# Optimization experiments

Hardware: AMD Instinct MI355X
Metric: run time of the kernel (lower is better)

The kernel has to match this reference:

```python
import jax, jax.numpy as jnp
from jax import lax
import numpy as np


D_MODEL = 1024
BATCH = 16
SEQ = 2048
DEPTH = 1

CHUNK = 64
Q_BLOCK = 128
MLA_HEADS = 8
QK_NOPE_DIM = 64
QK_ROPE_DIM = 32
V_HEAD_DIM = 64
Q_LORA_RANK = 256
KV_LORA_RANK = 128
ATTN_WIDTH = MLA_HEADS * V_HEAD_DIM
CONV_WIDTH = D_MODEL - ATTN_WIDTH
CONV_GROUPS = 8
SHORT_CONV_K = 3
D_FF = 2816
FFN_CONV_K = 3
ROPE_THETA = 10000.0
RMS_EPS = 1e-6
LN_EPS = 1e-5
DEEPNORM_ALPHA = (2.0 * DEPTH) ** 0.25
DEEPNORM_BETA = (8.0 * DEPTH) ** -0.25
IN_PROJ_WIDTH = Q_LORA_RANK + KV_LORA_RANK + QK_ROPE_DIM + 3 * CONV_WIDTH


def layer_norm(x, g=None, b=None):
    xf = x.astype(jnp.float32)
    mu = jnp.mean(xf, axis=-1, keepdims=True)
    var = jnp.mean(jnp.square(xf - mu), axis=-1, keepdims=True)
    y = (xf - mu) * lax.rsqrt(var + LN_EPS)
    if g is not None:
        y = y * g.astype(jnp.float32) + b.astype(jnp.float32)
    return y.astype(x.dtype)


def rms_norm(x, g):
    xf = x.astype(jnp.float32)
    y = xf * lax.rsqrt(jnp.mean(jnp.square(xf), axis=-1, keepdims=True) + RMS_EPS)
    return (y * g.astype(jnp.float32)).astype(x.dtype)


def group_rms_norm(y, n_groups, g):
    B, S, W = y.shape
    yf = y.reshape(B, S, n_groups, W // n_groups).astype(jnp.float32)
    yf = yf * lax.rsqrt(jnp.mean(jnp.square(yf), axis=-1, keepdims=True) + RMS_EPS)
    return (yf.reshape(B, S, W) * g.astype(jnp.float32)).astype(y.dtype)


def rope_cos_sin(positions, dim, dtype):
    inv_freq = ROPE_THETA ** (-jnp.arange(0, dim, 2, dtype=jnp.float32) / dim)
    ang = positions.astype(jnp.float32)[..., None] * inv_freq
    return jnp.cos(ang).astype(dtype), jnp.sin(ang).astype(dtype)


def apply_rope(x, cos, sin):
    x1, x2 = jnp.split(x, 2, axis=-1)
    return jnp.concatenate([x1 * cos - x2 * sin, x2 * cos + x1 * sin], axis=-1)


def causal_dwconv(u, w, b):
    K = w.shape[0]
    S = u.shape[1]
    up = jnp.pad(u, ((0, 0), (K - 1, 0), (0, 0)))
    y = b
    for k in range(K):
        y = y + w[k] * up[:, k:k + S]
    return y


def chunk_causal_mla_attention(q_nope, q_rope, k_nope, k_rope, v):
    B, S, H, _ = q_nope.shape
    nb = S // Q_BLOCK
    scale = (QK_NOPE_DIM + QK_ROPE_DIM) ** -0.5
    key_chunk = jnp.arange(S) // CHUNK

    def to_blocks(t):
        return t.reshape((B, nb, Q_BLOCK) + t.shape[2:]).swapaxes(0, 1)

    def block(args):
        qn, qr, bi = args
        s = (jnp.einsum('bqhd,bkhd->bhqk', qn, k_nope)
             + jnp.einsum('bqhr,bkr->bhqk', qr, k_rope)).astype(jnp.float32) * scale
        q_chunk = (bi * Q_BLOCK + jnp.arange(Q_BLOCK)) // CHUNK
        allowed = key_chunk[None, :] <= q_chunk[:, None]
        s = jnp.where(allowed[None, None], s, -1e30)
        p = jax.nn.softmax(s, axis=-1).astype(v.dtype)
        return jnp.einsum('bhqk,bkhd->bqhd', p, v)

    out = lax.map(block, (to_blocks(q_nope), to_blocks(q_rope), jnp.arange(nb)))
    return out.swapaxes(0, 1).reshape(B, S, H * V_HEAD_DIM)


def hybrid_mixer(h, cos, sin, w_in, q_norm_g, w_q_up, kv_norm_g, w_kv_up,
                 conv_w, conv_b, out_norm_g, w_out):
    B, S, _ = h.shape
    proj = h @ w_in
    splits = np.cumsum([Q_LORA_RANK, KV_LORA_RANK, QK_ROPE_DIM, CONV_WIDTH, CONV_WIDTH]).tolist()
    c_q, c_kv, k_rope_raw, gate_b, gate_c, conv_v = jnp.split(proj, splits, axis=-1)

    q = (rms_norm(c_q, q_norm_g) @ w_q_up).reshape(B, S, MLA_HEADS, QK_NOPE_DIM + QK_ROPE_DIM)
    q_nope, q_rope = q[..., :QK_NOPE_DIM], q[..., QK_NOPE_DIM:]
    q_rope = apply_rope(q_rope, cos[:, :, None, :], sin[:, :, None, :])
    kv = (rms_norm(c_kv, kv_norm_g) @ w_kv_up).reshape(B, S, MLA_HEADS, QK_NOPE_DIM + V_HEAD_DIM)
    k_nope, v = kv[..., :QK_NOPE_DIM], kv[..., QK_NOPE_DIM:]
    k_rope = apply_rope(k_rope_raw, cos, sin)
    y_attn = chunk_causal_mla_attention(q_nope, q_rope, k_nope, k_rope, v)

    y_conv = gate_b * causal_dwconv(gate_c * conv_v, conv_w, conv_b)

    y = jnp.concatenate([group_rms_norm(y_attn, MLA_HEADS, out_norm_g[:ATTN_WIDTH]),
                         group_rms_norm(y_conv, CONV_GROUPS, out_norm_g[ATTN_WIDTH:])], axis=-1)
    return y @ w_out


def conv_ffn(h, w_up, ffn_conv_w, ffn_conv_b, w_down):
    u = causal_dwconv(h @ w_up, ffn_conv_w, ffn_conv_b)
    g, val = jnp.split(u, 2, axis=-1)
    return (jax.nn.silu(g) * val) @ w_down


def setup_inputs(seed: int = 0) -> dict:
    key = jax.random.key(seed)
    ks = jax.random.split(key, 24)
    L, D = DEPTH, D_MODEL

    def nrm(k, shape, scale):
        return jax.random.normal(k, shape, jnp.float32) * scale

    def gain(k, shape):
        return 1.0 + 0.02 * jax.random.normal(k, shape, jnp.float32)

    offsets = jax.random.randint(ks[2], (BATCH,), 0, 4096, dtype=jnp.int32)
    positions = offsets[:, None] + jnp.arange(SEQ, dtype=jnp.int32)[None, :]
    return {
        'x': nrm(ks[0], (BATCH, SEQ, D), 1.0),
        'c': nrm(ks[1], (BATCH, D), 1.0),
        'positions': positions,
        'w_ada': nrm(ks[3], (L, D, 6 * D), D ** -0.5),
        'b_ada': nrm(ks[4], (L, 6 * D), 0.02),
        'w_in': nrm(ks[5], (L, D, IN_PROJ_WIDTH), D ** -0.5),
        'q_norm_g': gain(ks[6], (L, Q_LORA_RANK)),
        'w_q_up': nrm(ks[7], (L, Q_LORA_RANK, MLA_HEADS * (QK_NOPE_DIM + QK_ROPE_DIM)), Q_LORA_RANK ** -0.5),
        'kv_norm_g': gain(ks[8], (L, KV_LORA_RANK)),
        'w_kv_up': nrm(ks[9], (L, KV_LORA_RANK, MLA_HEADS * (QK_NOPE_DIM + V_HEAD_DIM)), KV_LORA_RANK ** -0.5),
        'conv_w': nrm(ks[10], (L, SHORT_CONV_K, CONV_WIDTH), SHORT_CONV_K ** -0.5),
        'conv_b': nrm(ks[11], (L, CONV_WIDTH), 0.02),
        'out_norm_g': gain(ks[12], (L, D)),
        'w_out': nrm(ks[13], (L, D, D), D ** -0.5 * DEEPNORM_BETA),
        'ln1_g': gain(ks[14], (L, D)),
        'ln1_b': nrm(ks[15], (L, D), 0.02),
        'w_up': nrm(ks[16], (L, D, 2 * D_FF), D ** -0.5),
        'ffn_conv_w': nrm(ks[17], (L, FFN_CONV_K, 2 * D_FF), FFN_CONV_K ** -0.5),
        'ffn_conv_b': nrm(ks[18], (L, 2 * D_FF), 0.02),
        'w_down': nrm(ks[19], (L, D_FF, D), D_FF ** -0.5 * DEEPNORM_BETA),
        'ln2_g': gain(ks[20], (L, D)),
        'ln2_b': nrm(ks[21], (L, D), 0.02),
    }


def reference(x, c, positions, w_ada, b_ada, w_in, q_norm_g, w_q_up, kv_norm_g, w_kv_up,
              conv_w, conv_b, out_norm_g, w_out, ln1_g, ln1_b, w_up, ffn_conv_w, ffn_conv_b,
              w_down, ln2_g, ln2_b):
    cos, sin = rope_cos_sin(positions, QK_ROPE_DIM, x.dtype)
    c_act = jax.nn.silu(c)
    for l in range(DEPTH):
        mod = c_act @ w_ada[l] + b_ada[l]
        shift_m, scale_m, gate_m, shift_f, scale_f, gate_f = [m[:, None, :] for m in jnp.split(mod, 6, axis=-1)]
        h = layer_norm(x) * (1.0 + scale_m) + shift_m
        mix = hybrid_mixer(h, cos, sin, w_in[l], q_norm_g[l], w_q_up[l], kv_norm_g[l], w_kv_up[l],
                           conv_w[l], conv_b[l], out_norm_g[l], w_out[l])
        x = layer_norm(DEEPNORM_ALPHA * x + gate_m * mix, ln1_g[l], ln1_b[l])
        h = layer_norm(x) * (1.0 + scale_f) + shift_f
        ff = conv_ffn(h, w_up[l], ffn_conv_w[l], ffn_conv_b[l], w_down[l])
        x = layer_norm(DEEPNORM_ALPHA * x + gate_f * ff, ln2_g[l], ln2_b[l])
    return x
```

## Files before the change

kernel.hip:

```cpp
#include <hip/hip_runtime.h>
#include <cstdio>
#include <cstdint>

#define LAS __attribute__((address_space(3)))
#define GAS __attribute__((address_space(1)))
typedef unsigned short bf16_t;
typedef short bf16x8 __attribute__((ext_vector_type(8)));
typedef short s16x4 __attribute__((ext_vector_type(4)));
typedef float f32x4 __attribute__((ext_vector_type(4)));
typedef float f32x2 __attribute__((ext_vector_type(2)));
typedef float f32x16 __attribute__((ext_vector_type(16)));
typedef unsigned u32x4 __attribute__((ext_vector_type(4)));
typedef unsigned u32x2 __attribute__((ext_vector_type(2)));
typedef GAS unsigned gu32;

#ifndef MK_N_LAUNCHES
#define MK_N_LAUNCHES 1
#endif

constexpr int D = 1024, NB = 16, SEQ = 2048, T = NB * SEQ, NH = 8, DFF = 2816, UPW = 2 * DFF;
constexpr int PW = 2048;
constexpr int QW = 768, INW = 1952;
constexpr float ALPHA = 1.189207115002721f;
constexpr float QSCALE = 0.10206207261596575f * 1.4426950408889634f;
// ... 209 lines not shown
                        u32x4 w; w.x = cvt_pk_bf16(v0[0], v0[1]); w.y = cvt_pk_bf16(v0[2], v0[3]); w.z = cvt_pk_bf16(v1[0], v1[1]); w.w = cvt_pk_bf16(v1[2], v1[3]);
                        *(u32x4*)(qcol + (size_t)t * QW + 8 * fq) = w;
                        if (m & 1) asm volatile("" ::: "memory"); }
            } else {
#pragma unroll
                for (int ai = 0; ai < 2; ++ai)
#pragma unroll
                    for (int m = 0; m < 4; ++m) { const int t = row0 + ai * HALF + m * 16;
                        const f32x4 sp = *(const f32x4*)(ssq + (size_t)t * 4);
                        const float f = rsqrtf(((sp[0] + sp[1]) + (sp[2] + sp[3])) * (1.f / 256.f) + 1e-6f) * QSCALE;
                        const f32x4 cs = *(const f32x4*)(rope + (size_t)t * 32 + 4 * fq), sn = *(const f32x4*)(rope + (size_t)t * 32 + 16 + 4 * fq);
                        const f32x4 a0 = acc[ai][bj][m][0], a1 = acc[ai][bj][m][1];
                        const f32x4 o1 = (a0 * cs - a1 * sn) * f, o2 = (a1 * cs + a0 * sn) * f;
                        u32x2 w1, w2; w1.x = cvt_pk_bf16(o1[0], o1[1]); w1.y = cvt_pk_bf16(o1[2], o1[3]); w2.x = cvt_pk_bf16(o2[0], o2[1]); w2.y = cvt_pk_bf16(o2[2], o2[3]);
                        *(u32x2*)(qcol + (size_t)t * QW + 4 * fq) = w1; *(u32x2*)(qcol + (size_t)t * QW + 16 + 4 * fq) = w2;
                        if (m & 1) asm volatile("" ::: "memory"); }
            } }
    }
};

struct EpiKV { static constexpr bool HAS_PREFETCH = false;
    bf16_t* KN; bf16_t* V; const float* ssq;
    __device__ __forceinline__ void operator()(const Acc& acc, const Unit& u, int wr, int wc, int fr, int fq) const {
        const int row0 = u.pm * BM + wr * 64 + fr; const int b = u.pm >> 3;
#pragma unroll
        for (int bj = 0; bj < 2; ++bj) { const int g = 8 * u.pn + 4 * bj + wc, head = g >> 2, part = g & 3;
            char* base = (part < 2) ? (char*)KN + (4 * part + fq) * 1024 + fr * 16 : (char*)V + (part - 2) * 4096 + fr * 64 + fq * 16;
            const int mstep = (part < 2) ? 256 : 1024;
            base += (size_t)(b * 8 + head) * 32 * 8192;
#pragma unroll
            for (int ai = 0; ai < 2; ++ai) { const int tile = (4 * u.pm + 2 * ai + wr) & 31;
#pragma unroll
                for (int m = 0; m < 4; ++m) { const int t = row0 + ai * HALF + m * 16;
                    const f32x4 sp = *(const f32x4*)(ssq + (size_t)t * 4);
                    const float f = rsqrtf(((sp[0] + sp[1]) + (sp[2] + sp[3])) * (1.f / 128.f) + 1e-6f);
                    const f32x4 v0 = acc[ai][bj][m][0] * f, v1 = acc[ai][bj][m][1] * f;
                    u32x4 w; w.x = cvt_pk_bf16(v0[0], v0[1]); w.y = cvt_pk_bf16(v0[2], v0[3]); w.z = cvt_pk_bf16(v1[0], v1[1]); w.w = cvt_pk_bf16(v1[2], v1[3]);
                    *(u32x4*)(base + (size_t)tile * 8192 + m * mstep) = w;
                    if (m & 1) asm volatile("" ::: "memory"); } } }
    }
};

template <int CTRL> __device__ __forceinline__ float dppf(float v) { return __builtin_bit_cast(float, __builtin_amdgcn_update_dpp(0, __builtin_bit_cast(int, v), CTRL, 0xf, 0xf, true)); }
template <int CTRL> __device__ __forceinline__ f32x4 dpp4(f32x4 v) { f32x4 r; r[0] = dppf<CTRL>(v[0]); r[1] = dppf<CTRL>(v[1]); r[2] = dppf<CTRL>(v[2]); r[3] = dppf<CTRL>(v[3]); return r; }

constexpr int CW_LDS = RING_BYTES + 1024;
struct EpiUp { static constexpr bool HAS_PREFETCH = true;
    bf16_t* ACT; float* E; const float* cw; const float* cb;
    __device__ __forceinline__ void prefetch(const Unit& u, int buf, LAS unsigned char* lds, int wid, int lane) const {
        if (wid < 4) { const float* base = (wid < 3) ? cw + (size_t)wid * UPW : cb;
            const float* src = base + 128 * u.pn + ((lane & 32) ? DFF : 0) + 4 * (lane & 31);
            __builtin_amdgcn_global_load_lds((const unsigned*)src, (LAS unsigned*)(lds + CW_LDS + buf * 4096 + wid * 1024), 16, 0, 0); }
    }
    __device__ __forceinline__ void run(const Acc& acc, const Unit& u, int wr, int wc, int fr, int fq, LAS unsigned char* lds, int buf) const {
        const int cl = 32 * wc + 8 * fq;
        const int cbase = 128 * u.pn + cl;
        const LAS float* wl = (const LAS float*)(lds + CW_LDS + buf * 4096) + cl;
        u32x2 res0[2][4];
#pragma unroll
        for (int n = 0; n < 2; ++n) { const int c0 = cbase + 4 * n;
            const f32x4 wg0 = *(const LAS f32x4*)(wl + 4 * n), wg1 = *(const LAS f32x4*)(wl + 256 + 4 * n), wg2 = *(const LAS f32x4*)(wl + 512 + 4 * n), bg = *(const LAS f32x4*)(wl + 768 + 4 * n);
            const f32x4 wv0 = *(const LAS f32x4*)(wl + 128 + 4 * n), wv1 = *(const LAS f32x4*)(wl + 384 + 4 * n), wv2 = *(const LAS f32x4*)(wl + 640 + 4 * n), bv = *(const LAS f32x4*)(wl + 896 + 4 * n);
#pragma unroll
            for (int ai = 0; ai < 2; ++ai) { f32x4 pg1 = {0.f, 0.f, 0.f, 0.f}, pg2 = pg1, pv1 = pg1, pv2 = pg1;
                const int blk = 4 * u.pm + 2 * ai + wr;
#pragma unroll
                for (int m = 0; m < 4; ++m) { const f32x4 gcur = acc[ai][0][m][n], vcur = acc[ai][1][m][n];
                    const f32x4 rg1 = dpp4<0x121>(gcur), rg2 = dpp4<0x122>(gcur), rv1 = dpp4<0x121>(vcur), rv2 = dpp4<0x122>(vcur);
                    const f32x4 g1 = (fr >= 1) ? rg1 : pg1, g2 = (fr >= 2) ? rg2 : pg2, v1 = (fr >= 1) ? rv1 : pv1, v2 = (fr >= 2) ? rv2 : pv2;
                    const f32x4 cg = bg + wg0 * g2 + wg1 * g1 + wg2 * gcur, cv = bv + wv0 * v2 + wv1 * v1 + wv2 * vcur;
                    f32x4 a; a[0] = silu_f(cg[0]) * cv[0]; a[1] = silu_f(cg[1]) * cv[1]; a[2] = silu_f(cg[2]) * cv[2]; a[3] = silu_f(cg[3]) * cv[3];
                    u32x2 w; w.x = cvt_pk_bf16(a[0], a[1]); w.y = cvt_pk_bf16(a[2], a[3]);
                    const int t = u.pm * BM + ai * HALF + wr * 64 + m * 16 + fr;
                    if (n == 0) res0[ai][m] = w;
                    else if (!(m == 0 && fr < 2)) { u32x4 o; o.x = res0[ai][m].x; o.y = res0[ai][m].y; o.z = w.x; o.w = w.y; *(u32x4*)(ACT + (size_t)t * DFF + cbase) = o; }
                    if (m == 0 && fr < 2) { float* e = E + ((size_t)blk * 4 + fr) * UPW + c0; *(f32x4*)e = gcur; *(f32x4*)(e + DFF) = vcur; }
                    if (m == 3 && fr >= 14) { float* e = E + ((size_t)blk * 4 + 2 + (fr - 14)) * UPW + c0; *(f32x4*)e = gcur; *(f32x4*)(e + DFF) = vcur; }
                    pg1 = rg1; pg2 = rg2; pv1 = rv1; pv2 = rv2; } } }
    }
};
}

namespace att {
constexpr int K_OFF = 0, KSLOT = 12288, V_OFF = 2 * KSLOT, VSLOT = 8192, WS_OFF = V_OFF + 2 * VSLOT, OST_OFF = WS_OFF + 8 * 256, LDS_END = OST_OFF + 8 * 4096;
static_assert(LDS_END <= RING_BYTES, "attention LDS");
__device__ __forceinline__ int crow(int r, int hi) { return (r & 3) + 8 * (r >> 2) + 4 * hi; }
typedef short v4i16_t __attribute__((ext_vector_type(4)));
__device__ __forceinline__ s16x4 vtr(const LAS unsigned char* p) { return __builtin_bit_cast(s16x4, __builtin_amdgcn_ds_read_tr16_b64_v4i16((LAS v4i16_t*)p)); }
__device__ __forceinline__ void glds(const char* src, LAS unsigned char* dst) { __builtin_amdgcn_global_load_lds((const unsigned*)src, (LAS unsigned*)dst, 16, 0, 0); }
#define ATT_WAIT_BAR() asm volatile("s_waitcnt vmcnt(0) lgkmcnt(0)\n\ts_barrier" ::: "memory")

__device__ __forceinline__ void attn_unit(int b, int h, int qb, const bf16_t* Q, const bf16_t* KN, const bf16_t* KR, const bf16_t* V, bf16_t* Y, const float* ong, LAS unsigned char* lds) {
    int tid = threadIdx.x; asm volatile("" : "+v"(tid));
    const int lane = tid & 63, r32 = lane & 31, hi = lane >> 5; const int wid = __builtin_amdgcn_readfirstlane(tid >> 6);
    const int NT = 4 * qb + 4, jmax = 4 * qb + (wid >> 1);
    const size_t bh = (size_t)(b * 8 + h);
    const char* kn_src = (const char*)KN + bh * 32 * 8192 + wid * 1024 + lane * 16;
    const char* v_src = (const char*)V + bh * 32 * 8192 + wid * 1024 + lane * 16;
    const char* kr_src = (const char*)KR + (size_t)b * 32 * 4096 + (wid & 3) * 1024 + lane * 16;
#define ATT_ISSUE(tile, slot) do { glds(kn_src + (size_t)(tile) * 8192, lds + K_OFF + (slot) * KSLOT + wid * 1024); glds(v_src + (size_t)(tile) * 8192, lds + V_OFF + (slot) * VSLOT + wid * 1024); \
        if (wid < 4) glds(kr_src + (size_t)(tile) * 4096, lds + K_OFF + (slot) * KSLOT + 8192 + wid * 1024); } while (0)
    ATT_ISSUE(0, 0);
    const int t0 = b * SEQ + 256 * qb + 32 * wid;
    bf16x8 qr[6];
    { const bf16_t* qp = Q + (size_t)(t0 + r32) * QW + 96 * h + 8 * hi;
#pragma unroll
      for (int ks = 0; ks < 6; ++ks) qr[ks] = *(const bf16x8*)(qp + 16 * ks); }
    float mrun = -1e30f, lrun = 0.f; f32x16 o[2]; o[0] = f32x16{}; o[1] = f32x16{};
    LAS float* wsf = (LAS float*)(lds + WS_OFF + wid * 256);
    for (int j = 0; j < NT; ++j) {
        ATT_WAIT_BAR();
        const int slot = j & 1;
        if (j + 1 < NT) ATT_ISSUE(j + 1, slot ^ 1);
        if (j <= jmax) {
            const LAS unsigned char* kp = lds + K_OFF + slot * KSLOT + hi * 1024 + r32 * 16;
            f32x16 p0 = f32x16{}, p1 = f32x16{};
#pragma unroll
            for (int ks = 0; ks < 6; ++ks) { const bf16x8 k0 = *(const LAS bf16x8*)(kp + ks * 2048), k1 = *(const LAS bf16x8*)(kp + ks * 2048 + 512);
                p0 = __builtin_amdgcn_mfma_f32_32x32x16_bf16(k0, qr[ks], p0, 0, 0, 0); p1 = __builtin_amdgcn_mfma_f32_32x32x16_bf16(k1, qr[ks], p1, 0, 0, 0); }
            float rm = fmaxf(p0[0], p1[0]);
#pragma unroll
            for (int r = 1; r < 16; ++r) rm = fmaxf(rm, fmaxf(p0[r], p1[r]));
            rm = fmaxf(rm, __shfl_xor(rm, 32));
            const float mn = fmaxf(mrun, rm);
            if (__any(mn > mrun)) {
                const float alpha = fexp2(mrun - mn); lrun *= alpha; mrun = mn;
                if (hi == 0) wsf[r32] = alpha;
#pragma unroll
                for (int r = 0; r < 16; ++r) { const float a = wsf[crow(r, hi)]; o[0][r] *= a; o[1][r] *= a; }
            }
            float sum = 0.f;
#pragma unroll
            for (int r = 0; r < 16; ++r) { p0[r] = fexp2(p0[r] - mrun); p1[r] = fexp2(p1[r] - mrun); sum += p0[r] + p1[r]; }
            lrun += sum;
            bf16x8 pa[4];
            { u32x4 w0, w1, w2, w3;
              w0.x = cvt_pk_bf16(p0[0], p0[1]); w0.y = cvt_pk_bf16(p0[2], p0[3]); w0.z = cvt_pk_bf16(p0[4], p0[5]); w0.w = cvt_pk_bf16(p0[6], p0[7]);
              w1.x = cvt_pk_bf16(p0[8], p0[9]); w1.y = cvt_pk_bf16(p0[10], p0[11]); w1.z = cvt_pk_bf16(p0[12], p0[13]); w1.w = cvt_pk_bf16(p0[14], p0[15]);
              w2.x = cvt_pk_bf16(p1[0], p1[1]); w2.y = cvt_pk_bf16(p1[2], p1[3]); w2.z = cvt_pk_bf16(p1[4], p1[5]); w2.w = cvt_pk_bf16(p1[6], p1[7]);
              w3.x = cvt_pk_bf16(p1[8], p1[9]); w3.y = cvt_pk_bf16(p1[10], p1[11]); w3.z = cvt_pk_bf16(p1[12], p1[13]); w3.w = cvt_pk_bf16(p1[14], p1[15]);
              pa[0] = __builtin_bit_cast(bf16x8, w0); pa[1] = __builtin_bit_cast(bf16x8, w1); pa[2] = __builtin_bit_cast(bf16x8, w2); pa[3] = __builtin_bit_cast(bf16x8, w3); }
            const LAS unsigned char* vp = lds + V_OFF + slot * VSLOT + ((lane >> 4) & 1) * 32 + (lane & 3) * 8 + (4 * hi + ((lane & 15) >> 2)) * 64;
#pragma unroll
            for (int d0 = 0; d0 < 2; ++d0)
#pragma unroll
                for (int ks = 0; ks < 4; ++ks) { const s16x4 lo = vtr(vp + d0 * 4096 + ks * 1024), hh = vtr(vp + d0 * 4096 + ks * 1024 + 512);
                    const bf16x8 vf = {lo[0], lo[1], lo[2], lo[3], hh[0], hh[1], hh[2], hh[3]};
                    o[d0] = __builtin_amdgcn_mfma_f32_32x32x16_bf16(pa[ks], vf, o[d0], 0, 0, 0); }
        }
    }
    { const float lt = lrun + __shfl_xor(lrun, 32);
      if (hi == 0) wsf[r32] = frcp(lt);
      const float g0 = ong[64 * h + r32], g1 = ong[64 * h + 32 + r32];
      LAS bf16_t* stg = (LAS bf16_t*)(lds + OST_OFF + wid * 4096);
#pragma unroll
      for (int r = 0; r < 16; ++r) { const float inv = wsf[crow(r, hi)]; const float a = o[0][r] * inv, c = o[1][r] * inv;
          float ss = a * a + c * c;
          ss += __shfl_xor(ss, 1); ss += __shfl_xor(ss, 2); ss += __shfl_xor(ss, 4); ss += __shfl_xor(ss, 8); ss += __shfl_xor(ss, 16);
          const float rs = rsqrtf(ss * (1.f / 64.f) + 1e-6f);
          const unsigned w = cvt_pk_bf16(a * rs * g0, c * rs * g1);
          const int orow = crow(r, hi); stg[orow * 64 + r32] = (bf16_t)(w & 0xffffu); stg[orow * 64 + 32 + r32] = (bf16_t)(w >> 16); }
      bf16_t* Yw = Y + (size_t)t0 * D + 64 * h;
#pragma unroll
      for (int i = 0; i < 4; ++i) { const int row = i * 8 + (lane >> 3), ch = lane & 7; const u32x4 v = *(const LAS u32x4*)(stg + row * 64 + ch * 8); *(u32x4*)(Yw + (size_t)row * D + ch * 8) = v; } }
    asm volatile("s_waitcnt lgkmcnt(0)\n\ts_barrier" ::: "memory");
#undef ATT_ISSUE
}
}

#define XB_TMO      128
#define XB_XCNT(j)  (256  + 64 * (j))
#define XB_XSUB(j)  (1280 + 64 * (j))
#define XB_XGEN(j)  (2304 + 64 * (j))
#define XB_TOP      3328
#define XB_TOPGEN   3392
#define XCD_BAR_WORDS 3456
#define XB_SPIN_CAP (1u << 18)
__device__ __forceinline__ unsigned xb_ld(unsigned* p)              { return __hip_atomic_load(p, __ATOMIC_RELAXED, __HIP_MEMORY_SCOPE_AGENT); }
__device__ __forceinline__ unsigned xb_add(unsigned* p, unsigned v) { return __hip_atomic_fetch_add(p, v, __ATOMIC_RELAXED, __HIP_MEMORY_SCOPE_AGENT); }
__device__ __forceinline__ unsigned xb_xcc_id() { return (unsigned)__builtin_amdgcn_s_getreg((3 << 11) | 20) & 0xFu; }
#define XB_SPIN(cond, bar) do { unsigned _sp = 0; while (cond) { __builtin_amdgcn_s_sleep(1); \
    if ((++_sp & 255u) == 0u) { if (xb_ld(&(bar)[XB_TMO])) break; if (_sp > XB_SPIN_CAP) { atomicAdd(&(bar)[XB_TMO], 1u); break; } } } } while (0)
struct XcdBarrier { unsigned* bar; unsigned x; volatile LAS unsigned* st; };
__device__ __forceinline__ XcdBarrier xcd_barrier_post(unsigned* bar, volatile LAS unsigned* st) {
    XcdBarrier b; b.bar = bar; b.x = xb_xcc_id(); b.st = st;
    if (threadIdx.x == 0) (void)xb_add(&bar[XB_XCNT(b.x)], 1u);
    return b;
}
__device__ __forceinline__ void xcd_barrier_complete(unsigned* bar, unsigned x, unsigned& nloc, unsigned& nx) {
    const unsigned G = gridDim.x * gridDim.y * gridDim.z;
    unsigned sum, cnt, mine, sp = 0u;
    for (;;) {
        sum = 0u; cnt = 0u; mine = 0u;
#pragma unroll
        for (unsigned j = 0; j < 16; ++j) { const unsigned c = xb_ld(&bar[XB_XCNT(j)]); sum += c; cnt += (c > 0u) ? 1u : 0u; mine = (j == x) ? c : mine; }
        if (sum == G) break;
        __builtin_amdgcn_s_sleep(1);
        if ((++sp & 255u) == 0u) { if (xb_ld(&bar[XB_TMO])) break; if (sp > XB_SPIN_CAP) { atomicAdd(&bar[XB_TMO], 1u); break; } }
    }
    nloc = mine > 0u ? mine : 1u; nx = cnt > 0u ? cnt : 1u;
}
__device__ __forceinline__ void xcd_barrier(const XcdBarrier& b) {
    asm volatile("s_waitcnt vmcnt(0)" ::: "memory");
    __syncthreads();
    if (threadIdx.x == 0) {
        unsigned* bar = b.bar;
        __builtin_amdgcn_s_waitcnt(0);
        unsigned nloc = b.st[0], nx = b.st[1];
        if (nloc == 0u) { xcd_barrier_complete(bar, b.x, nloc, nx); b.st[0] = nloc; b.st[1] = nx; }
        const unsigned old = xb_add(&bar[XB_XSUB(b.x)], 1u);
        const unsigned gen = old / nloc;
        if (old + 1u == (gen + 1u) * nloc) {
            __builtin_amdgcn_fence(__ATOMIC_RELEASE, "agent");
            asm volatile("s_waitcnt vmcnt(0)" ::: "memory");
            const unsigned og = xb_add(&bar[XB_TOP], 1u);
            const unsigned tg = og / nx;
            if (og + 1u == (tg + 1u) * nx) xb_add(&bar[XB_TOPGEN], 1u);
            else XB_SPIN(xb_ld(&bar[XB_TOPGEN]) == tg, bar);
            __builtin_amdgcn_fence(__ATOMIC_ACQUIRE, "agent");
            xb_add(&bar[XB_XGEN(b.x)], 1u);
            asm volatile("s_waitcnt vmcnt(0)" ::: "memory");
        } else {
            XB_SPIN(xb_ld(&bar[XB_XGEN(b.x)]) == gen, bar);
            __builtin_amdgcn_fence(__ATOMIC_ACQUIRE, "agent");
            asm volatile("s_waitcnt vmcnt(0)" ::: "memory");
        }
    }
    __syncthreads();
}

struct Args { const float* in[22]; const int* pos; float* out; unsigned char* ws; int ph_lo, ph_hi; };
__constant__ float c_invfreq[16] = {1.0f, 0.5623413251903491f, 0.31622776601683794f, 0.1778279410038923f, 0.1f, 0.05623413251903491f, 0.03162277660168379f, 0.01778279410038923f,
                                    0.01f, 0.005623413251903491f, 0.0031622776601683794f, 0.001778279410038923f, 0.001f, 0.0005623413251903491f, 0.00031622776601683794f, 0.0001778279410038923f};

__device__ __forceinline__ int colmap(int which, int s) {
    const int p = (s & ~31) + pg8::perm32(s & 31);
    switch (which) {
        case 0: return p < 416 ? p : (p < 512 ? -1 : p - 96);
        case 1: return ((s >> 5) % 3 == 2) ? s : p;
        case 4: { const int pn = s >> 8, bj = (s >> 7) & 1, wc = (s >> 5) & 3; return bj * DFF + 128 * pn + 32 * wc + pg8::perm32(s & 31); }
        default: return p;
    }
}
__device__ __forceinline__ void p0_transpose_item(const float* W, int ldw, int Ksrc, const float* kscale, bf16_t* WT, int Kdst, int which, LAS float* scr, int item, int nblk, int lane) {
    const int kb = item / nblk, nb = item % nblk, k0 = 64 * kb, s0 = 32 * nb;
    const int cm = colmap(which, s0 + (lane & 31));
    float tv[32];
#pragma unroll
    for (int i = 0; i < 32; ++i) { const int k = k0 + 2 * i + (lane >> 5); tv[i] = (cm >= 0 && k < Ksrc) ? W[(size_t)k * ldw + cm] : 0.f; }
// ... 96 lines not shown
    }
    SEAM(0);
    if (IN(1)) {
        OPAQUE_LANE(ln);
        for (int row0 = gw * 16; row0 < T; row0 += NGW * 16) { const int b = row0 / SEQ; const float* mb = MOD + b * 6144;
            f32x4 sc[4], sh[4];
#pragma unroll
            for (int j = 0; j < 4; ++j) { const int col = 4 * ln + 256 * j; sh[j] = *(const f32x4*)(mb + col); sc[j] = *(const f32x4*)(mb + 1024 + col) + 1.f; }
            for (int rr = 0; rr < 16; ++rr) { const int t = row0 + rr; const float* xr = x + (size_t)t * D;
                f32x4 v[4]; float s = 0.f;
#pragma unroll
                for (int j = 0; j < 4; ++j) { v[j] = *(const f32x4*)(xr + 4 * ln + 256 * j); s += (v[j][0] + v[j][1]) + (v[j][2] + v[j][3]); }
                const float mean = wave_sum(s) * (1.f / D); float q = 0.f;
#pragma unroll
                for (int j = 0; j < 4; ++j) { v[j] = v[j] - mean; q += (v[j][0] * v[j][0] + v[j][1] * v[j][1]) + (v[j][2] * v[j][2] + v[j][3] * v[j][3]); }
                const float rstd = rsqrtf(wave_sum(q) * (1.f / D) + 1e-5f);
#pragma unroll
                for (int j = 0; j < 4; ++j) { const f32x4 o = v[j] * rstd * sc[j] + sh[j]; u32x2 w; w.x = cvt_pk_bf16(o[0], o[1]); w.y = cvt_pk_bf16(o[2], o[3]);
                    *(u32x2*)(HB + (size_t)t * D + 4 * ln + 256 * j) = w; } } }
    }
    SEAM(1);
    if (IN(2)) {
        pg8::Gemm g{HB, D, WIN, T, PW, D}; pg8::StaticOrder S; S.init(T, PW, G, bx);
        pg8::EpiP E1{P, SSQQ, SSQKV};
        pg8::gemm_phase<pg8::EpiP, true>(lds, g, S, E1);
    }
    SEAM(2);
    if (IN(3)) {
        OPAQUE_LANE(ln);
#ifndef P3_MASK
#define P3_MASK 15
#endif
        if (P3_MASK & 1) { pg8::Gemm g{P, PW, WQ, T, QW, 256}; pg8::StaticOrder S; S.init(T, QW, G, bx); pg8::EpiQ E2{Qb, SSQQ, ROPE}; pg8::gemm_phase<pg8::EpiQ, true>(lds, g, S, E2); }
        if (P3_MASK & 2) { pg8::Gemm g{P + 256, PW, WKV, T, 1024, 256}; pg8::StaticOrder S; S.init(T, 1024, G, bx); pg8::EpiKV E3{KN, Vb, SSQKV}; pg8::gemm_phase<pg8::EpiKV, true>(lds, g, S, E3); }
        if (P3_MASK & 4) for (int row0 = gw * 16; row0 < T; row0 += NGW * 16) {
            const int c0 = 8 * ln;
            float w0[8], w1[8], w2[8], cb8[8], gn[8];
#pragma unroll
            for (int e = 0; e < 8; ++e) { w0[e] = conv_w[c0 + e]; w1[e] = conv_w[512 + c0 + e]; w2[e] = conv_w[1024 + c0 + e]; cb8[e] = conv_b[c0 + e]; gn[e] = ong[512 + c0 + e]; }
            float um2[8], um1[8];
#pragma unroll
            for (int e = 0; e < 8; ++e) { um2[e] = 0.f; um1[e] = 0.f; }
            if ((row0 % SEQ) != 0) {
                const u32x4 a2 = *(const u32x4*)(P + (size_t)(row0 - 2) * PW + 1024 + c0), b2 = *(const u32x4*)(P + (size_t)(row0 - 2) * PW + 1536 + c0);
                const u32x4 a1 = *(const u32x4*)(P + (size_t)(row0 - 1) * PW + 1024 + c0), b1 = *(const u32x4*)(P + (size_t)(row0 - 1) * PW + 1536 + c0);
#pragma unroll
                for (int e = 0; e < 4; ++e) { um2[2 * e] = bf_lo(a2[e]) * bf_lo(b2[e]); um2[2 * e + 1] = bf_hi(a2[e]) * bf_hi(b2[e]); um1[2 * e] = bf_lo(a1[e]) * bf_lo(b1[e]); um1[2 * e + 1] = bf_hi(a1[e]) * bf_hi(b1[e]); }
            }
            for (int rr = 0; rr < 16; ++rr) { const int t = row0 + rr; const bf16_t* pr = P + (size_t)t * PW;
                const u32x4 gb = *(const u32x4*)(pr + 512 + c0), gc = *(const u32x4*)(pr + 1024 + c0), cv = *(const u32x4*)(pr + 1536 + c0);
                float u0[8], yv[8]; float ss = 0.f;
#pragma unroll
                for (int e = 0; e < 4; ++e) { u0[2 * e] = bf_lo(gc[e]) * bf_lo(cv[e]); u0[2 * e + 1] = bf_hi(gc[e]) * bf_hi(cv[e]); }
#pragma unroll
                for (int e = 0; e < 8; ++e) { const float gbe = (e & 1) ? bf_hi(gb[e >> 1]) : bf_lo(gb[e >> 1]);
                    yv[e] = gbe * (cb8[e] + w0[e] * um2[e] + w1[e] * um1[e] + w2[e] * u0[e]); ss += yv[e] * yv[e]; um2[e] = um1[e]; um1[e] = u0[e]; }
                ss += __shfl_xor(ss, 1); ss += __shfl_xor(ss, 2); ss += __shfl_xor(ss, 4);
                const float rs = rsqrtf(ss * (1.f / 64.f) + 1e-6f);
                u32x4 o; o.x = cvt_pk_bf16(yv[0] * rs * gn[0], yv[1] * rs * gn[1]); o.y = cvt_pk_bf16(yv[2] * rs * gn[2], yv[3] * rs * gn[3]);
                o.z = cvt_pk_bf16(yv[4] * rs * gn[4], yv[5] * rs * gn[5]); o.w = cvt_pk_bf16(yv[6] * rs * gn[6], yv[7] * rs * gn[7]);
                *(u32x4*)(Y + (size_t)t * D + 512 + c0) = o; }
        }
        if (P3_MASK & 8) for (int tl = gw; tl < NB * 32; tl += NGW) { const int t = tl * 64 + ln; const bf16_t* pr = P + (size_t)t * PW + 384;
            u32x4 raw[4];
#pragma unroll
            for (int e = 0; e < 4; ++e) raw[e] = *(const u32x4*)(pr + 8 * e);
            float xv[32];
#pragma unroll
            for (int e = 0; e < 16; ++e) { xv[2 * e] = bf_lo(raw[e >> 2][e & 3]); xv[2 * e + 1] = bf_hi(raw[e >> 2][e & 3]); }
            float cs[16], sn[16];
#pragma unroll
            for (int e = 0; e < 4; ++e) { const f32x4 c4 = *(const f32x4*)(ROPE + (size_t)t * 32 + 4 * e), s4 = *(const f32x4*)(ROPE + (size_t)t * 32 + 16 + 4 * e);
                cs[4 * e] = c4[0]; cs[4 * e + 1] = c4[1]; cs[4 * e + 2] = c4[2]; cs[4 * e + 3] = c4[3]; sn[4 * e] = s4[0]; sn[4 * e + 1] = s4[1]; sn[4 * e + 2] = s4[2]; sn[4 * e + 3] = s4[3]; }
            float ov[32];
#pragma unroll
            for (int i = 0; i < 16; ++i) { ov[i] = xv[i] * cs[i] - xv[16 + i] * sn[i]; ov[16 + i] = xv[16 + i] * cs[i] + xv[i] * sn[i]; }
            char* dst = (char*)KR + (size_t)tl * 4096 + ln * 16;
#pragma unroll
            for (int c = 0; c < 4; ++c) { u32x4 o; o.x = cvt_pk_bf16(ov[8 * c], ov[8 * c + 1]); o.y = cvt_pk_bf16(ov[8 * c + 2], ov[8 * c + 3]); o.z = cvt_pk_bf16(ov[8 * c + 4], ov[8 * c + 5]); o.w = cvt_pk_bf16(ov[8 * c + 6], ov[8 * c + 7]);
                *(u32x4*)(dst + c * 1024) = o; } }
    }
    SEAM(3);
    if (IN(4)) {
        for (int it = vcu; it < 256; it += G) { const int bh = it >> 1, e = it & 1, b = bh >> 3, h = bh & 7;
            for (int i = 0; i < 4; ++i) { const int qb = (i == 0) ? 7 - e : (i == 1) ? e : (i == 2) ? 5 - e : 2 + e;
                att::attn_unit(b, h, qb, Qb, KN, KR, Vb, Y, ong, lds); } }
    }
    SEAM(4);
    if (IN(5)) {
        pg8::Gemm g{Y, D, WOUT, T, D, D}; pg8::StaticOrder S; S.init(T, D, G, bx); pg8::EpiStore E4{MIX, D};
        pg8::gemm_phase<pg8::EpiStore, true>(lds, g, S, E4);
    }
    SEAM(5);
    if (IN(6)) {
        OPAQUE_LANE(ln);
        for (int row0 = gw * 16; row0 < T; row0 += NGW * 16) { const int b = row0 / SEQ; const float* mb = MOD + b * 6144;
            f32x4 gt[4], g1v[4], b1v[4], sc[4], sh[4];
#pragma unroll
            for (int j = 0; j < 4; ++j) { const int col = 4 * ln + 256 * j; gt[j] = *(const f32x4*)(mb + 2048 + col); g1v[j] = *(const f32x4*)(ln1g + col); b1v[j] = *(const f32x4*)(ln1b + col);
                sh[j] = *(const f32x4*)(mb + 3072 + col); sc[j] = *(const f32x4*)(mb + 4096 + col) + 1.f; }
            for (int rr = 0; rr < 16; ++rr) { const int t = row0 + rr;
                f32x4 v[4]; float s = 0.f;
#pragma unroll
                for (int j = 0; j < 4; ++j) { const int col = 4 * ln + 256 * j; const f32x4 xv = *(const f32x4*)(x + (size_t)t * D + col); const u32x2 mw = *(const u32x2*)(MIX + (size_t)t * D + col);
                    const f32x4 mx = {bf_lo(mw.x), bf_hi(mw.x), bf_lo(mw.y), bf_hi(mw.y)};
                    v[j] = xv * ALPHA + gt[j] * mx; s += (v[j][0] + v[j][1]) + (v[j][2] + v[j][3]); }
                float mean = wave_sum(s) * (1.f / D); float q = 0.f;
#pragma unroll
                for (int j = 0; j < 4; ++j) { v[j] = v[j] - mean; q += (v[j][0] * v[j][0] + v[j][1] * v[j][1]) + (v[j][2] * v[j][2] + v[j][3] * v[j][3]); }
                float rstd = rsqrtf(wave_sum(q) * (1.f / D) + 1e-5f);
                s = 0.f;
#pragma unroll
                for (int j = 0; j < 4; ++j) { v[j] = v[j] * rstd * g1v[j] + b1v[j]; *(f32x4*)(out + (size_t)t * D + 4 * ln + 256 * j) = v[j]; s += (v[j][0] + v[j][1]) + (v[j][2] + v[j][3]); }
                mean = wave_sum(s) * (1.f / D); q = 0.f;
#pragma unroll
                for (int j = 0; j < 4; ++j) { v[j] = v[j] - mean; q += (v[j][0] * v[j][0] + v[j][1] * v[j][1]) + (v[j][2] * v[j][2] + v[j][3] * v[j][3]); }
                rstd = rsqrtf(wave_sum(q) * (1.f / D) + 1e-5f);
#pragma unroll
                for (int j = 0; j < 4; ++j) { const f32x4 o = v[j] * rstd * sc[j] + sh[j]; u32x2 w; w.x = cvt_pk_bf16(o[0], o[1]); w.y = cvt_pk_bf16(o[2], o[3]);
                    *(u32x2*)(HB + (size_t)t * D + 4 * ln + 256 * j) = w; } } }
    }
    SEAM(6);
    if (IN(7)) {
        pg8::Gemm g{HB, D, WUP, T, UPW, D}; pg8::StaticOrder S; S.init(T, UPW, G, bx); pg8::EpiUp E5{ACT, E, fcw, fcb};
        pg8::gemm_phase<pg8::EpiUp, true>(lds, g, S, E5);
    }
    SEAM(7);
    if (IN(8)) {
        OPAQUE_LANE(ln);
        constexpr int NITEM = 512 * 2 * (DFF / 4);
        for (int it = (gw * 64 + ln); it < NITEM; it += NGW * 64) { const int c4 = it % (DFF / 4), rb = it / (DFF / 4), rr = rb & 1, blk = rb >> 1; const int c0 = 4 * c4;
            const bool first = (blk & 31) == 0;
            const float* e0 = E + ((size_t)blk * 4 + rr) * UPW + c0;
            const float* em1 = (rr == 0) ? E + ((size_t)(blk - 1) * 4 + 3) * UPW + c0 : E + ((size_t)blk * 4 + 0) * UPW + c0;
            const float* em2 = (rr == 0) ? E + ((size_t)(blk - 1) * 4 + 2) * UPW + c0 : E + ((size_t)(blk - 1) * 4 + 3) * UPW + c0;
            const f32x4 z = {0.f, 0.f, 0.f, 0.f};
            const f32x4 g0 = *(const f32x4*)e0, v0 = *(const f32x4*)(e0 + DFF);
            const bool has1 = !(first && rr == 0), has2 = !first;
            const f32x4 g1 = has1 ? *(const f32x4*)em1 : z, v1 = has1 ? *(const f32x4*)(em1 + DFF) : z;
            const f32x4 g2 = has2 ? *(const f32x4*)em2 : z, v2 = has2 ? *(const f32x4*)(em2 + DFF) : z;
            const f32x4 wg0 = *(const f32x4*)(fcw + c0), wg1 = *(const f32x4*)(fcw + UPW + c0), wg2 = *(const f32x4*)(fcw + 2 * UPW + c0), bg = *(const f32x4*)(fcb + c0);
            const f32x4 wv0 = *(const f32x4*)(fcw + DFF + c0), wv1 = *(const f32x4*)(fcw + UPW + DFF + c0), wv2 = *(const f32x4*)(fcw + 2 * UPW + DFF + c0), bv = *(const f32x4*)(fcb + DFF + c0);
            const f32x4 cg = bg + wg0 * g2 + wg1 * g1 + wg2 * g0, cv = bv + wv0 * v2 + wv1 * v1 + wv2 * v0;
            u32x2 w; w.x = cvt_pk_bf16(silu_f(cg[0]) * cv[0], silu_f(cg[1]) * cv[1]); w.y = cvt_pk_bf16(silu_f(cg[2]) * cv[2], silu_f(cg[3]) * cv[3]);
            *(u32x2*)(ACT + (size_t)(64 * blk + rr) * DFF + c0) = w; }
    }
    SEAM(8);
    if (IN(9)) {
        pg8::Gemm g{ACT, DFF, WDN, T, D, DFF}; pg8::StaticOrder S; S.init(T, D, G, bx); pg8::EpiStore E6{FF, D};
        pg8::gemm_phase<pg8::EpiStore, true>(lds, g, S, E6);
    }
    SEAM(9);
    if (IN(10)) {
        OPAQUE_LANE(ln);
        for (int row0 = gw * 16; row0 < T; row0 += NGW * 16) { const int b = row0 / SEQ; const float* mb = MOD + b * 6144;
            f32x4 gt[4], g2v[4], b2v[4];
#pragma unroll
            for (int j = 0; j < 4; ++j) { const int col = 4 * ln + 256 * j; gt[j] = *(const f32x4*)(mb + 5120 + col); g2v[j] = *(const f32x4*)(ln2g + col); b2v[j] = *(const f32x4*)(ln2b + col); }
            for (int rr = 0; rr < 16; ++rr) { const int t = row0 + rr;
                f32x4 v[4]; float s = 0.f;
#pragma unroll
                for (int j = 0; j < 4; ++j) { const int col = 4 * ln + 256 * j; const f32x4 xv = *(const f32x4*)(out + (size_t)t * D + col); const u32x2 mw = *(const u32x2*)(FF + (size_t)t * D + col);
                    const f32x4 mx = {bf_lo(mw.x), bf_hi(mw.x), bf_lo(mw.y), bf_hi(mw.y)};
                    v[j] = xv * ALPHA + gt[j] * mx; s += (v[j][0] + v[j][1]) + (v[j][2] + v[j][3]); }
                const float mean = wave_sum(s) * (1.f / D); float q = 0.f;
#pragma unroll
                for (int j = 0; j < 4; ++j) { v[j] = v[j] - mean; q += (v[j][0] * v[j][0] + v[j][1] * v[j][1]) + (v[j][2] * v[j][2] + v[j][3] * v[j][3]); }
                const float rstd = rsqrtf(wave_sum(q) * (1.f / D) + 1e-5f);
#pragma unroll
// ... 29 lines not shown
```

Baseline: 1.151 ms.

## Pipeline attention units with triple-buffered K/V and lazy softmax rescaling

Replaces the per-unit attention call with a persistent phase loop that triple-buffers K/V tiles, prefetches the next unit's first tiles and Q fragments while the current unit finishes, and uses partial vmcnt waits instead of full drains. It also folds the running max into the QK MFMA accumulator init, rescales only when the max grows past a threshold, uses max3 and split-accumulator sums, and moves the output RMS norm to a vectorized fp32 staging pass. The unit-to-(b,h,qb) mapping is reordered. In exchange it uses more LDS, adds inline asm that manages m0 and hard-coded vmcnt counts, and the threshold rescaling may change numerics slightly.

```diff
diff --git a/kernel.hip b/kernel.hip
--- a/kernel.hip
+++ b/kernel.hip
@@ -315,89 +315,125 @@
 }
 
 namespace att {
-constexpr int K_OFF = 0, KSLOT = 12288, V_OFF = 2 * KSLOT, VSLOT = 8192, WS_OFF = V_OFF + 2 * VSLOT, OST_OFF = WS_OFF + 8 * 256, LDS_END = OST_OFF + 8 * 4096;
+constexpr int NSLOT = 3, K_OFF = 0, KSLOT = 12288, V_OFF = NSLOT * KSLOT, VSLOT = 8192, WS_OFF = V_OFF + NSLOT * VSLOT, OST_OFF = WS_OFF + 8 * 256, LDS_END = OST_OFF + 8 * 8192;
 static_assert(LDS_END <= RING_BYTES, "attention LDS");
 __device__ __forceinline__ int crow(int r, int hi) { return (r & 3) + 8 * (r >> 2) + 4 * hi; }
 typedef short v4i16_t __attribute__((ext_vector_type(4)));
 __device__ __forceinline__ s16x4 vtr(const LAS unsigned char* p) { return __builtin_bit_cast(s16x4, __builtin_amdgcn_ds_read_tr16_b64_v4i16((LAS v4i16_t*)p)); }
-__device__ __forceinline__ void glds(const char* src, LAS unsigned char* dst) { __builtin_amdgcn_global_load_lds((const unsigned*)src, (LAS unsigned*)dst, 16, 0, 0); }
-#define ATT_WAIT_BAR() asm volatile("s_waitcnt vmcnt(0) lgkmcnt(0)\n\ts_barrier" ::: "memory")
-
-__device__ __forceinline__ void attn_unit(int b, int h, int qb, const bf16_t* Q, const bf16_t* KN, const bf16_t* KR, const bf16_t* V, bf16_t* Y, const float* ong, LAS unsigned char* lds) {
+__device__ __forceinline__ void glds(const char* src, LAS unsigned char* dst) { unsigned keep; const unsigned d = (unsigned)__builtin_amdgcn_readfirstlane((int)(unsigned)(uintptr_t)dst);
+    asm volatile("s_mov_b32 %0, m0\n\ts_mov_b32 m0, %2\n\ts_nop 0\n\tglobal_load_lds_dwordx4 %1, off\n\ts_mov_b32 m0, %0" : "=&s"(keep) : "v"(src), "s"(d) : "memory"); }
+__device__ __forceinline__ float max3f(float a, float b, float c) { float r; asm("v_max3_f32 %0, %1, %2, %3" : "=v"(r) : "v"(a), "v"(b), "v"(c)); return r; }
+__device__ __forceinline__ float max2f(float a, float b) { float r; asm("v_max_f32_e32 %0, %1, %2" : "=v"(r) : "v"(a), "v"(b)); return r; }
+__device__ __forceinline__ float fadd_s(float a, float b) { float r; asm("v_add_f32_e32 %0, %1, %2" : "=v"(r) : "v"(a), "v"(b)); return r; }
+constexpr float THRL = 4.0f;
+
+struct AUnit { int b, h, qb; };
+__device__ __forceinline__ bool unit_of(int k, int vcu, int G, AUnit& u) {
+    const int it = vcu + (k >> 2) * G, r = k & 3; if (it >= 256) return false;
+    const int grp = it >> 3, i8 = it & 7, bh = grp * 4 + r; u.b = bh >> 3; u.h = bh & 7;
+    u.qb = (r == 0) ? 7 - i8 : (r == 1) ? i8 : (r == 2) ? 7 - (i8 ^ 1) : (i8 ^ 1); return true;
+}
+__device__ __forceinline__ void attn_phase(int vcu, int G, const bf16_t* Q, const bf16_t* KN, const bf16_t* KR, const bf16_t* V, bf16_t* Y, const float* ong, LAS unsigned char* lds) {
     int tid = threadIdx.x; asm volatile("" : "+v"(tid));
     const int lane = tid & 63, r32 = lane & 31, hi = lane >> 5; const int wid = __builtin_amdgcn_readfirstlane(tid >> 6);
-    const int NT = 4 * qb + 4, jmax = 4 * qb + (wid >> 1);
-    const size_t bh = (size_t)(b * 8 + h);
-    const char* kn_src = (const char*)KN + bh * 32 * 8192 + wid * 1024 + lane * 16;
-    const char* v_src = (const char*)V + bh * 32 * 8192 + wid * 1024 + lane * 16;
-    const char* kr_src = (const char*)KR + (size_t)b * 32 * 4096 + (wid & 3) * 1024 + lane * 16;
-#define ATT_ISSUE(tile, slot) do { glds(kn_src + (size_t)(tile) * 8192, lds + K_OFF + (slot) * KSLOT + wid * 1024); glds(v_src + (size_t)(tile) * 8192, lds + V_OFF + (slot) * VSLOT + wid * 1024); \
-        if (wid < 4) glds(kr_src + (size_t)(tile) * 4096, lds + K_OFF + (slot) * KSLOT + 8192 + wid * 1024); } while (0)
-    ATT_ISSUE(0, 0);
-    const int t0 = b * SEQ + 256 * qb + 32 * wid;
-    bf16x8 qr[6];
-    { const bf16_t* qp = Q + (size_t)(t0 + r32) * QW + 96 * h + 8 * hi;
-#pragma unroll
-      for (int ks = 0; ks < 6; ++ks) qr[ks] = *(const bf16x8*)(qp + 16 * ks); }
-    float mrun = -1e30f, lrun = 0.f; f32x16 o[2]; o[0] = f32x16{}; o[1] = f32x16{};
+    const int lo16 = wid * 1024 + lane * 16;
     LAS float* wsf = (LAS float*)(lds + WS_OFF + wid * 256);
-    for (int j = 0; j < NT; ++j) {
-        ATT_WAIT_BAR();
-        const int slot = j & 1;
-        if (j + 1 < NT) ATT_ISSUE(j + 1, slot ^ 1);
-        if (j <= jmax) {
-            const LAS unsigned char* kp = lds + K_OFF + slot * KSLOT + hi * 1024 + r32 * 16;
-            f32x16 p0 = f32x16{}, p1 = f32x16{};
-#pragma unroll
-            for (int ks = 0; ks < 6; ++ks) { const bf16x8 k0 = *(const LAS bf16x8*)(kp + ks * 2048), k1 = *(const LAS bf16x8*)(kp + ks * 2048 + 512);
-                p0 = __builtin_amdgcn_mfma_f32_32x32x16_bf16(k0, qr[ks], p0, 0, 0, 0); p1 = __builtin_amdgcn_mfma_f32_32x32x16_bf16(k1, qr[ks], p1, 0, 0, 0); }
-            float rm = fmaxf(p0[0], p1[0]);
-#pragma unroll
-            for (int r = 1; r < 16; ++r) rm = fmaxf(rm, fmaxf(p0[r], p1[r]));
-            rm = fmaxf(rm, __shfl_xor(rm, 32));
-            const float mn = fmaxf(mrun, rm);
-            if (__any(mn > mrun)) {
-                const float alpha = fexp2(mrun - mn); lrun *= alpha; mrun = mn;
-                if (hi == 0) wsf[r32] = alpha;
-#pragma unroll
-                for (int r = 0; r < 16; ++r) { const float a = wsf[crow(r, hi)]; o[0][r] *= a; o[1][r] *= a; }
+    const int kl = hi * 1024 + r32 * 16, vl = ((lane >> 4) & 1) * 32 + (lane & 3) * 8 + (4 * hi + ((lane & 15) >> 2)) * 64;
+#define ATT_ISSUE(U, tile, slot) do { const size_t bh_ = (size_t)((U).b * 8 + (U).h); \
+        glds((const char*)KN + (bh_ * 32 + (tile)) * 8192 + lo16, lds + K_OFF + (slot) * KSLOT + wid * 1024); glds((const char*)V + (bh_ * 32 + (tile)) * 8192 + lo16, lds + V_OFF + (slot) * VSLOT + wid * 1024); \
+        if (wid < 4) glds((const char*)KR + ((size_t)(U).b * 32 + (tile)) * 4096 + lo16, lds + K_OFF + (slot) * KSLOT + 8192 + wid * 1024); } while (0)
+#define ATT_QLOAD(dst, U) do { const bf16_t* qp_ = Q + (size_t)((U).b * SEQ + 256 * (U).qb + 32 * wid + r32) * QW + 96 * (U).h + 8 * hi; \
+        _Pragma("unroll") for (int ks = 0; ks < 6; ++ks) dst[ks] = *(const bf16x8*)(qp_ + 16 * ks); } while (0)
+    AUnit cur, nxt;
+    if (!unit_of(0, vcu, G, cur)) return;
+    bf16x8 qr[6], qn[6];
+    ATT_QLOAD(qr, cur);
+    asm volatile("" : "+v"(qr[0]), "+v"(qr[1]), "+v"(qr[2]), "+v"(qr[3]), "+v"(qr[4]), "+v"(qr[5]));
+    ATT_ISSUE(cur, 0, 0); ATT_ISSUE(cur, 1, 1);
+    int slot = 0;
+    for (int k = 0;; ++k) {
+        const bool has_next = unit_of(k + 1, vcu, G, nxt);
+        const int NT = 4 * cur.qb + 4, jmax = 4 * cur.qb + (wid >> 1);
+        float mrun = 0.f, lrun = 0.f; f32x16 o[2]; o[0] = f32x16{}; o[1] = f32x16{}; f32x16 negm = f32x16{};
+        for (int j = 0; j < NT; ++j) {
+            if (j == 0 && k > 0) { if (wid < 4) asm volatile("s_waitcnt vmcnt(13) lgkmcnt(0)\n\ts_barrier" ::: "memory"); else asm volatile("s_waitcnt vmcnt(12) lgkmcnt(0)\n\ts_barrier" ::: "memory"); }
+            else if (j + 1 < NT || has_next) { if (wid < 4) asm volatile("s_waitcnt vmcnt(3) lgkmcnt(0)\n\ts_barrier" ::: "memory"); else asm volatile("s_waitcnt vmcnt(2) lgkmcnt(0)\n\ts_barrier" ::: "memory"); }
+            else asm volatile("s_waitcnt vmcnt(0) lgkmcnt(0)\n\ts_barrier" ::: "memory");
+            { const int s2 = (slot == 0) ? 2 : slot - 1;
+              if (j + 2 < NT) ATT_ISSUE(cur, j + 2, s2); else if (has_next) ATT_ISSUE(nxt, j + 2 - NT, s2); }
+            if (j == NT - 1 && has_next) ATT_QLOAD(qn, nxt);
+            if (j <= jmax) {
+                const LAS unsigned char* kp = lds + K_OFF + slot * KSLOT + kl;
+                f32x16 p0, p1;
+#pragma unroll
+                for (int ks = 0; ks < 6; ++ks) { const bf16x8 k0 = *(const LAS bf16x8*)(kp + ks * 2048), k1 = *(const LAS bf16x8*)(kp + ks * 2048 + 512);
+                    if (ks == 0) { p0 = __builtin_amdgcn_mfma_f32_32x32x16_bf16(k0, qr[0], negm, 0, 0, 0); p1 = __builtin_amdgcn_mfma_f32_32x32x16_bf16(k1, qr[0], negm, 0, 0, 0); }
+                    else { p0 = __builtin_amdgcn_mfma_f32_32x32x16_bf16(k0, qr[ks], p0, 0, 0, 0); p1 = __builtin_amdgcn_mfma_f32_32x32x16_bf16(k1, qr[ks], p1, 0, 0, 0); } }
+                float rm;
+                { float a = max3f(p0[0], p0[1], p1[0]), c = max3f(p0[2], p0[3], p1[1]); a = max3f(a, p1[2], p1[3]);
+#pragma unroll
+                  for (int r = 4; r < 16; r += 4) { a = max3f(a, p0[r], p0[r + 1]); c = max3f(c, p0[r + 2], p0[r + 3]); a = max3f(a, p1[r], p1[r + 1]); c = max3f(c, p1[r + 2], p1[r + 3]); }
+                  rm = max2f(a, c); rm = max2f(rm, __shfl_xor(rm, 32)); }
+                if (j == 0 || __any(rm > THRL)) {
+                    const float dl = (j == 0) ? rm : fmaxf(rm, 0.f);
+                    mrun += dl;
+#pragma unroll
+                    for (int r = 0; r < 16; ++r) { p0[r] -= dl; p1[r] -= dl; }
+#pragma unroll
+                    for (int r = 0; r < 16; ++r) negm[r] = -mrun;
+                    if (j != 0) { const float alpha = fexp2(-dl); lrun *= alpha;
+                        if (hi == 0) wsf[r32] = alpha;
+#pragma unroll
+                        for (int r = 0; r < 16; ++r) { const float a_ = wsf[crow(r, hi)]; o[0][r] *= a_; o[1][r] *= a_; } }
+                }
+#pragma unroll
+                for (int r = 0; r < 16; ++r) { p0[r] = fexp2(p0[r]); p1[r] = fexp2(p1[r]); }
+                { float s0 = fadd_s(p0[0], p1[0]), s1 = fadd_s(p0[1], p1[1]);
+#pragma unroll
+                  for (int r = 2; r < 16; r += 2) { s0 = fadd_s(s0, p0[r]); s1 = fadd_s(s1, p0[r + 1]); s0 = fadd_s(s0, p1[r]); s1 = fadd_s(s1, p1[r + 1]); }
+                  lrun = fadd_s(lrun, fadd_s(s0, s1)); }
+                bf16x8 pa[4];
+                { u32x4 w0, w1, w2, w3;
+                  w0.x = cvt_pk_bf16(p0[0], p0[1]); w0.y = cvt_pk_bf16(p0[2], p0[3]); w0.z = cvt_pk_bf16(p0[4], p0[5]); w0.w = cvt_pk_bf16(p0[6], p0[7]);
+                  w1.x = cvt_pk_bf16(p0[8], p0[9]); w1.y = cvt_pk_bf16(p0[10], p0[11]); w1.z = cvt_pk_bf16(p0[12], p0[13]); w1.w = cvt_pk_bf16(p0[14], p0[15]);
+                  w2.x = cvt_pk_bf16(p1[0], p1[1]); w2.y = cvt_pk_bf16(p1[2], p1[3]); w2.z = cvt_pk_bf16(p1[4], p1[5]); w2.w = cvt_pk_bf16(p1[6], p1[7]);
+                  w3.x = cvt_pk_bf16(p1[8], p1[9]); w3.y = cvt_pk_bf16(p1[10], p1[11]); w3.z = cvt_pk_bf16(p1[12], p1[13]); w3.w = cvt_pk_bf16(p1[14], p1[15]);
+                  pa[0] = __builtin_bit_cast(bf16x8, w0); pa[1] = __builtin_bit_cast(bf16x8, w1); pa[2] = __builtin_bit_cast(bf16x8, w2); pa[3] = __builtin_bit_cast(bf16x8, w3); }
+                const LAS unsigned char* vp = lds + V_OFF + slot * VSLOT + vl;
+#pragma unroll
+                for (int d0 = 0; d0 < 2; ++d0)
+#pragma unroll
+                    for (int ks = 0; ks < 4; ++ks) { const s16x4 lo = vtr(vp + d0 * 4096 + ks * 1024), hh = vtr(vp + d0 * 4096 + ks * 1024 + 512);
+                        const bf16x8 vf = {lo[0], lo[1], lo[2], lo[3], hh[0], hh[1], hh[2], hh[3]};
+                        o[d0] = __builtin_amdgcn_mfma_f32_32x32x16_bf16(pa[ks], vf, o[d0], 0, 0, 0); }
             }
-            float sum = 0.f;
-#pragma unroll
-            for (int r = 0; r < 16; ++r) { p0[r] = fexp2(p0[r] - mrun); p1[r] = fexp2(p1[r] - mrun); sum += p0[r] + p1[r]; }
-            lrun += sum;
-            bf16x8 pa[4];
-            { u32x4 w0, w1, w2, w3;
-              w0.x = cvt_pk_bf16(p0[0], p0[1]); w0.y = cvt_pk_bf16(p0[2], p0[3]); w0.z = cvt_pk_bf16(p0[4], p0[5]); w0.w = cvt_pk_bf16(p0[6], p0[7]);
-              w1.x = cvt_pk_bf16(p0[8], p0[9]); w1.y = cvt_pk_bf16(p0[10], p0[11]); w1.z = cvt_pk_bf16(p0[12], p0[13]); w1.w = cvt_pk_bf16(p0[14], p0[15]);
-              w2.x = cvt_pk_bf16(p1[0], p1[1]); w2.y = cvt_pk_bf16(p1[2], p1[3]); w2.z = cvt_pk_bf16(p1[4], p1[5]); w2.w = cvt_pk_bf16(p1[6], p1[7]);
-              w3.x = cvt_pk_bf16(p1[8], p1[9]); w3.y = cvt_pk_bf16(p1[10], p1[11]); w3.z = cvt_pk_bf16(p1[12], p1[13]); w3.w = cvt_pk_bf16(p1[14], p1[15]);
-              pa[0] = __builtin_bit_cast(bf16x8, w0); pa[1] = __builtin_bit_cast(bf16x8, w1); pa[2] = __builtin_bit_cast(bf16x8, w2); pa[3] = __builtin_bit_cast(bf16x8, w3); }
-            const LAS unsigned char* vp = lds + V_OFF + slot * VSLOT + ((lane >> 4) & 1) * 32 + (lane & 3) * 8 + (4 * hi + ((lane & 15) >> 2)) * 64;
-#pragma unroll
-            for (int d0 = 0; d0 < 2; ++d0)
-#pragma unroll
-                for (int ks = 0; ks < 4; ++ks) { const s16x4 lo = vtr(vp + d0 * 4096 + ks * 1024), hh = vtr(vp + d0 * 4096 + ks * 1024 + 512);
-                    const bf16x8 vf = {lo[0], lo[1], lo[2], lo[3], hh[0], hh[1], hh[2], hh[3]};
-                    o[d0] = __builtin_amdgcn_mfma_f32_32x32x16_bf16(pa[ks], vf, o[d0], 0, 0, 0); }
+            slot = (slot == 2) ? 0 : slot + 1;
         }
-    }
-    { const float lt = lrun + __shfl_xor(lrun, 32);
-      if (hi == 0) wsf[r32] = frcp(lt);
-      const float g0 = ong[64 * h + r32], g1 = ong[64 * h + 32 + r32];
-      LAS bf16_t* stg = (LAS bf16_t*)(lds + OST_OFF + wid * 4096);
-#pragma unroll
-      for (int r = 0; r < 16; ++r) { const float inv = wsf[crow(r, hi)]; const float a = o[0][r] * inv, c = o[1][r] * inv;
-          float ss = a * a + c * c;
-          ss += __shfl_xor(ss, 1); ss += __shfl_xor(ss, 2); ss += __shfl_xor(ss, 4); ss += __shfl_xor(ss, 8); ss += __shfl_xor(ss, 16);
-          const float rs = rsqrtf(ss * (1.f / 64.f) + 1e-6f);
-          const unsigned w = cvt_pk_bf16(a * rs * g0, c * rs * g1);
-          const int orow = crow(r, hi); stg[orow * 64 + r32] = (bf16_t)(w & 0xffffu); stg[orow * 64 + 32 + r32] = (bf16_t)(w >> 16); }
-      bf16_t* Yw = Y + (size_t)t0 * D + 64 * h;
-#pragma unroll
-      for (int i = 0; i < 4; ++i) { const int row = i * 8 + (lane >> 3), ch = lane & 7; const u32x4 v = *(const LAS u32x4*)(stg + row * 64 + ch * 8); *(u32x4*)(Yw + (size_t)row * D + ch * 8) = v; } }
-    asm volatile("s_waitcnt lgkmcnt(0)\n\ts_barrier" ::: "memory");
+        { const float lt = lrun + __shfl_xor(lrun, 32);
+          if (hi == 0) wsf[r32] = frcp(lt);
+          LAS float* stg = (LAS float*)(lds + OST_OFF + wid * 8192);
+#pragma unroll
+          for (int r = 0; r < 16; ++r) { const float inv = wsf[crow(r, hi)]; const int orow = crow(r, hi); stg[orow * 64 + r32] = o[0][r] * inv; stg[orow * 64 + 32 + r32] = o[1][r] * inv; }
+          const int ch = lane & 7;
+          const f32x4 ga = *(const f32x4*)(ong + 64 * cur.h + 8 * ch), gb = *(const f32x4*)(ong + 64 * cur.h + 8 * ch + 4);
+          bf16_t* Yw = Y + (size_t)(cur.b * SEQ + 256 * cur.qb + 32 * wid) * D + 64 * cur.h + 8 * ch;
+#pragma unroll
+          for (int i = 0; i < 4; ++i) { const int row = i * 8 + (lane >> 3);
+              const f32x4 va = *(const LAS f32x4*)(stg + row * 64 + 8 * ch), vb = *(const LAS f32x4*)(stg + row * 64 + 8 * ch + 4);
+              float ss = (va[0] * va[0] + va[1] * va[1]) + (va[2] * va[2] + va[3] * va[3]) + (vb[0] * vb[0] + vb[1] * vb[1]) + (vb[2] * vb[2] + vb[3] * vb[3]);
+              ss += pg8::dppf<0xB1>(ss); ss += pg8::dppf<0x4E>(ss); ss += pg8::dppf<0x141>(ss);
+              const float rs = rsqrtf(ss * (1.f / 64.f) + 1e-6f);
+              const f32x4 oa = va * rs * ga, ob = vb * rs * gb;
+              u32x4 w; w.x = cvt_pk_bf16(oa[0], oa[1]); w.y = cvt_pk_bf16(oa[2], oa[3]); w.z = cvt_pk_bf16(ob[0], ob[1]); w.w = cvt_pk_bf16(ob[2], ob[3]);
+              *(u32x4*)(Yw + (size_t)row * D) = w; } }
+        if (!has_next) break;
+        cur = nxt;
+#pragma unroll
+        for (int ks = 0; ks < 6; ++ks) qr[ks] = qn[ks];
+    }
+    asm volatile("s_waitcnt vmcnt(0) lgkmcnt(0)\n\ts_barrier" ::: "memory");
 #undef ATT_ISSUE
+#undef ATT_QLOAD
 }
 }
 
@@ -660,9 +696,7 @@
     }
     SEAM(3);
     if (IN(4)) {
-        for (int it = vcu; it < 256; it += G) { const int bh = it >> 1, e = it & 1, b = bh >> 3, h = bh & 7;
-            for (int i = 0; i < 4; ++i) { const int qb = (i == 0) ? 7 - e : (i == 1) ? e : (i == 2) ? 5 - e : 2 + e;
-                att::attn_unit(b, h, qb, Qb, KN, KR, Vb, Y, ong, lds); } }
+        att::attn_phase(vcu, G, Qb, KN, KR, Vb, Y, ong, lds);
     }
     SEAM(4);
     if (IN(5)) {
```

Result: faster. 1.128 ms (-2.0%).
